# Performance work log

Hardware: AMD Instinct MI355X
Metric: run time of the kernel (lower is better)

## Reference

```python
import functools
import jax, jax.numpy as jnp
from jax import lax

D_MODEL = 1024
BATCH = 4
SEQ = 4096
DEPTH = 1
DEC_BATCH = 128
DEC_SEQ = 4
PAST_LEN = 2048

HEAD_DIM = 64
WINDOWS = (128, 512, 2048)
DILATIONS = (1, 4, 16)
N_GROUPS = 3
HEADS_PER_GROUP = 4
N_HEADS = N_GROUPS * HEADS_PER_GROUP
ATTN_WIDTH = N_HEADS * HEAD_DIM
ATTN_OUT_WIDTH = HEADS_PER_GROUP * HEAD_DIM
ATTN_SCALE = HEAD_DIM ** -0.5
ROT_DIM = HEAD_DIM // 4
ROPE_THETA = 500000.0
CONV_CH = D_MODEL // 2
CONV_WIDTH = 31
D_FF = 256 * ((8 * D_MODEL // 3 + 255) // 256)
NORM_EPS = 1e-6
IN_SPLITS = (CONV_CH, 2 * CONV_CH, 2 * CONV_CH + ATTN_WIDTH, 2 * CONV_CH + 2 * ATTN_WIDTH, 2 * CONV_CH + 3 * ATTN_WIDTH)
IN_WIDTH = 2 * CONV_CH + 3 * ATTN_WIDTH + 2 * D_MODEL


def rmsnorm(x, g):
    xf = x.astype(jnp.float32)
    y = xf * lax.rsqrt(jnp.mean(xf * xf, axis=-1, keepdims=True) + NORM_EPS)
    return (y * g.astype(jnp.float32)).astype(x.dtype)


def swiglu_ffn(x, w_in, w_out):
    gate, up = jnp.split(x @ w_in, 2, axis=-1)
    return (jax.nn.silu(gate) * up) @ w_out


def rotary(x, pos):
    half = ROT_DIM // 2
    inv = jnp.float32(ROPE_THETA) ** (-jnp.arange(half, dtype=jnp.float32) * (2.0 / ROT_DIM))
    ang = pos.astype(jnp.float32)[:, None] * inv[None, :]
    cos = jnp.cos(ang)[:, None, :]
    sin = jnp.sin(ang)[:, None, :]
    xf = x.astype(jnp.float32)
    x1 = xf[..., :half]
    x2 = xf[..., half:ROT_DIM]
    out = jnp.concatenate([x1 * cos - x2 * sin, x2 * cos + x1 * sin, xf[..., ROT_DIM:]], axis=-1)
    return out.astype(x.dtype)


def mix_project(h, pos, w_in, b_gate, q_norm, k_norm):
    u_a, u_b, q, k, v, gates = jnp.split(h @ w_in, list(IN_SPLITS), axis=-1)
    u = u_a * jax.nn.sigmoid(u_b)
    shp = h.shape[:-1] + (N_HEADS, HEAD_DIM)
    q = rotary(rmsnorm(q.reshape(shp), q_norm), pos)
    k = rotary(rmsnorm(k.reshape(shp), k_norm), pos)
    v = v.reshape(shp)
    gates = jax.nn.sigmoid((gates + b_gate).astype(jnp.float32)).astype(h.dtype)
    return u, q, k, v, gates


def conv_branch(conv_in, conv_w, conv_b, ln_g, ln_b, w_conv_out):
    y = lax.conv_general_dilated(conv_in, conv_w[:, None, :], window_strides=(1,), padding="VALID",
                                 dimension_numbers=("NWC", "WIO", "NWC"), feature_group_count=CONV_CH) + conv_b
    yf = y.astype(jnp.float32)
    mu = jnp.mean(yf, axis=-1, keepdims=True)
    var = jnp.mean(jnp.square(yf - mu), axis=-1, keepdims=True)
    yn = ((yf - mu) * lax.rsqrt(var + NORM_EPS) * ln_g.astype(jnp.float32) + ln_b.astype(jnp.float32)).astype(y.dtype)
    return jax.nn.silu(yn) @ w_conv_out


def _with_prev_block(xb):
    prev = jnp.concatenate([jnp.zeros_like(xb[:, :1]), xb[:, :-1]], axis=1)
    return jnp.concatenate([prev, xb], axis=2)


def _band_scores(q, k, window, dil):
    b, tp, h, e = q.shape
    blk = window // dil
    nb = tp // window
    qb = q.reshape(b, nb, blk, dil, h, e)
    kb = _with_prev_block(k.reshape(b, nb, blk, dil, h, e))
    s = jnp.einsum("bnidhe,bnjdhe->bnidhj", qb, kb).astype(jnp.float32) * ATTN_SCALE
    i = jnp.arange(blk)[:, None]
    j = jnp.arange(2 * blk)[None, :]
    n = jnp.arange(nb)[:, None, None]
    rel = i + blk - j
    valid = (rel >= 0) & (rel <= blk) & (n * blk + j - blk >= 0)
    s = jnp.where(valid[None, :, :, None, None, :], s, -jnp.inf)
    return s.reshape(b, tp, h, 2 * blk)


def _band_values(p, v, window, dil):
    b, tp, h, e = v.shape
    blk = window // dil
    nb = tp // window
    vb = _with_prev_block(v.reshape(b, nb, blk, dil, h, e))
    pb = p.reshape(b, nb, blk, dil, h, 2 * blk).astype(v.dtype)
    return jnp.einsum("bnidhj,bnjdhe->bnidhe", pb, vb).reshape(b, tp, h, e)


def dilated_attention_prompt(q, k, v):
    b, t = q.shape[:2]
    w_max = max(WINDOWS)
    tp = -(-t // w_max) * w_max
    pad = ((0, 0), (0, tp - t), (0, 0), (0, 0))
    q, k, v = jnp.pad(q, pad), jnp.pad(k, pad), jnp.pad(v, pad)
    groups = list(zip(WINDOWS, DILATIONS))
    scores = [_band_scores(q[:, :, g * HEADS_PER_GROUP:(g + 1) * HEADS_PER_GROUP],
                           k[:, :, g * HEADS_PER_GROUP:(g + 1) * HEADS_PER_GROUP], w, d)
              for g, (w, d) in enumerate(groups)]
    p = jax.nn.softmax(jnp.concatenate(scores, axis=-1), axis=-1)
    outs = []
    off = 0
    for g, (w, d) in enumerate(groups):
        nk = scores[g].shape[-1]
        outs.append(_band_values(p[..., off:off + nk], v[:, :, g * HEADS_PER_GROUP:(g + 1) * HEADS_PER_GROUP], w, d))
        off += nk
    out = functools.reduce(jnp.add, outs)
    return out[:, :t].reshape(b, t, ATTN_OUT_WIDTH)


def dilated_attention_sample(q, k_full, v_full):
    b, s_len = q.shape[:2]
    scores, vals = [], []
    for g, (w, d) in enumerate(zip(WINDOWS, DILATIONS)):
        kf, vf = k_full[g], v_full[g]
        past = kf.shape[1] - s_len
        nk = w // d + 1
        idx = past + jnp.arange(s_len)[:, None] - d * jnp.arange(nk)[None, :]
        valid = idx >= 0
        idxc = jnp.maximum(idx, 0)
        kg = jnp.take(kf, idxc, axis=1)
        vals.append(jnp.take(vf, idxc, axis=1))
        sc = jnp.einsum("bshe,bsjhe->bshj", q[:, :, g * HEADS_PER_GROUP:(g + 1) * HEADS_PER_GROUP], kg)
        sc = sc.astype(jnp.float32) * ATTN_SCALE
        scores.append(jnp.where(valid[None, :, None, :], sc, -jnp.inf))
    p = jax.nn.softmax(jnp.concatenate(scores, axis=-1), axis=-1)
    outs = []
    off = 0
    for g in range(N_GROUPS):
        nk = scores[g].shape[-1]
        outs.append(jnp.einsum("bshj,bsjhe->bshe", p[..., off:off + nk].astype(vals[g].dtype), vals[g]))
        off += nk
    out = functools.reduce(jnp.add, outs)
    return out.reshape(b, s_len, ATTN_OUT_WIDTH)


def merge_branches(a, b_attn, gates, w_attn_out, w_out):
    g_a, g_b = jnp.split(gates, 2, axis=-1)
    return (g_a * a + g_b * (b_attn @ w_attn_out)) @ w_out


def setup_inputs(seed: int = 0) -> dict:
    key = jax.random.key(seed)
    ks = iter(jax.random.split(key, 40))
    nrm = lambda shape, scale: scale * jax.random.normal(next(ks), shape, jnp.float32)
    gain = lambda shape: 1.0 + nrm(shape, 0.02)
    L = DEPTH
    lens = [min(w, PAST_LEN) for w in WINDOWS]
    cshape = lambda n: (L, DEC_BATCH, n, HEADS_PER_GROUP, HEAD_DIM)
    return {
        "x_prompt": nrm((BATCH, SEQ, D_MODEL), 1.0),
        "x_sample": nrm((DEC_BATCH, DEC_SEQ, D_MODEL), 1.0),
        "cache_k_w128": nrm(cshape(lens[0]), 1.0),
        "cache_v_w128": nrm(cshape(lens[0]), 1.0),
        "cache_k_w512": nrm(cshape(lens[1]), 1.0),
        "cache_v_w512": nrm(cshape(lens[1]), 1.0),
        "cache_k_w2048": nrm(cshape(lens[2]), 1.0),
        "cache_v_w2048": nrm(cshape(lens[2]), 1.0),
        "state_conv": nrm((L, DEC_BATCH, CONV_WIDTH - 1, CONV_CH), 0.5),
        "ffn1_norm": gain((L, D_MODEL)),
        "ffn1_w_in": nrm((L, D_MODEL, 2 * D_FF), D_MODEL ** -0.5),
        "ffn1_w_out": nrm((L, D_FF, D_MODEL), D_FF ** -0.5),
        "mix_norm": gain((L, D_MODEL)),
        "w_in": nrm((L, D_MODEL, IN_WIDTH), D_MODEL ** -0.5),
        "b_gate": nrm((L, 2 * D_MODEL), 0.02),
        "q_norm": gain((L, N_HEADS, HEAD_DIM)),
        "k_norm": gain((L, N_HEADS, HEAD_DIM)),
        "conv_w": nrm((L, CONV_WIDTH, CONV_CH), CONV_WIDTH ** -0.5),
        "conv_b": nrm((L, CONV_CH), 0.02),
        "conv_ln_g": gain((L, CONV_CH)),
        "conv_ln_b": nrm((L, CONV_CH), 0.02),
        "w_conv_out": nrm((L, CONV_CH, D_MODEL), CONV_CH ** -0.5),
        "w_attn_out": nrm((L, ATTN_OUT_WIDTH, D_MODEL), ATTN_OUT_WIDTH ** -0.5),
        "w_out": nrm((L, D_MODEL, D_MODEL), D_MODEL ** -0.5),
        "ffn2_norm": gain((L, D_MODEL)),
        "ffn2_w_in": nrm((L, D_MODEL, 2 * D_FF), D_MODEL ** -0.5),
        "ffn2_w_out": nrm((L, D_FF, D_MODEL), D_FF ** -0.5),
    }


def reference(x_prompt, x_sample, cache_k_w128, cache_v_w128, cache_k_w512, cache_v_w512, cache_k_w2048, cache_v_w2048,
              state_conv, ffn1_norm, ffn1_w_in, ffn1_w_out, mix_norm, w_in, b_gate, q_norm, k_norm, conv_w, conv_b,
              conv_ln_g, conv_ln_b, w_conv_out, w_attn_out, w_out, ffn2_norm, ffn2_w_in, ffn2_w_out):
    t = x_prompt.shape[1]
    s_len = x_sample.shape[1]
    pos_p = jnp.arange(t)
    pos_s = PAST_LEN + jnp.arange(s_len)
    cache_k = (cache_k_w128, cache_k_w512, cache_k_w2048)
    cache_v = (cache_v_w128, cache_v_w512, cache_v_w2048)
    new_k_p = [[] for _ in range(N_GROUPS)]
    new_v_p = [[] for _ in range(N_GROUPS)]
    new_k_s = [[] for _ in range(N_GROUPS)]
    new_v_s = [[] for _ in range(N_GROUPS)]
    new_conv_p, new_conv_s = [], []
    xp, xs = x_prompt, x_sample
    for l in range(DEPTH):
        xp = xp + 0.5 * swiglu_ffn(rmsnorm(xp, ffn1_norm[l]), ffn1_w_in[l], ffn1_w_out[l])
        xs = xs + 0.5 * swiglu_ffn(rmsnorm(xs, ffn1_norm[l]), ffn1_w_in[l], ffn1_w_out[l])
        hp = rmsnorm(xp, mix_norm[l])
        hs = rmsnorm(xs, mix_norm[l])
        up, qp, kp, vp, gp = mix_project(hp, pos_p, w_in[l], b_gate[l], q_norm[l], k_norm[l])
        us, qs, ks, vs, gs = mix_project(hs, pos_s, w_in[l], b_gate[l], q_norm[l], k_norm[l])
        conv_in_p = jnp.concatenate([jnp.zeros((up.shape[0], CONV_WIDTH - 1, CONV_CH), up.dtype), up], axis=1)
        conv_in_s = jnp.concatenate([state_conv[l].astype(us.dtype), us], axis=1)
        a_p = conv_branch(conv_in_p, conv_w[l], conv_b[l], conv_ln_g[l], conv_ln_b[l], w_conv_out[l])
        a_s = conv_branch(conv_in_s, conv_w[l], conv_b[l], conv_ln_g[l], conv_ln_b[l], w_conv_out[l])
        new_conv_p.append(conv_in_p[:, -(CONV_WIDTH - 1):])
        new_conv_s.append(conv_in_s[:, -(CONV_WIDTH - 1):])
        b_p = dilated_attention_prompt(qp, kp, vp)
        k_full, v_full = [], []
        for g, w in enumerate(WINDOWS):
            hsl = slice(g * HEADS_PER_GROUP, (g + 1) * HEADS_PER_GROUP)
            kf = jnp.concatenate([cache_k[g][l].astype(ks.dtype), ks[:, :, hsl]], axis=1)
            vf = jnp.concatenate([cache_v[g][l].astype(vs.dtype), vs[:, :, hsl]], axis=1)
            k_full.append(kf)
            v_full.append(vf)
            keep_p = min(w, t)
            keep_s = min(w, PAST_LEN + s_len)
            new_k_p[g].append(kp[:, t - keep_p:, hsl])
            new_v_p[g].append(vp[:, t - keep_p:, hsl])
            new_k_s[g].append(kf[:, kf.shape[1] - keep_s:])
            new_v_s[g].append(vf[:, vf.shape[1] - keep_s:])
        b_s = dilated_attention_sample(qs, k_full, v_full)
        xp = xp + merge_branches(a_p, b_p, gp, w_attn_out[l], w_out[l])
        xs = xs + merge_branches(a_s, b_s, gs, w_attn_out[l], w_out[l])
        xp = xp + 0.5 * swiglu_ffn(rmsnorm(xp, ffn2_norm[l]), ffn2_w_in[l], ffn2_w_out[l])
        xs = xs + 0.5 * swiglu_ffn(rmsnorm(xs, ffn2_norm[l]), ffn2_w_in[l], ffn2_w_out[l])
    return (xp, xs,
            jnp.stack(new_k_p[0]), jnp.stack(new_v_p[0]), jnp.stack(new_k_p[1]), jnp.stack(new_v_p[1]),
# ... rest of the reference not shown
```

## Files before the change

### kernel.hip

```cpp
#include <hip/hip_runtime.h>
#include <cstdio>
#include <cstdint>
namespace pg8 {
#define PG8_LAS __attribute__((address_space(3)))
typedef unsigned short bf16_t;
typedef short bf16x8 __attribute__((ext_vector_type(8)));
typedef float f32x4 __attribute__((ext_vector_type(4)));
typedef unsigned u32x4 __attribute__((ext_vector_type(4)));
constexpr int BM = 256, BK = 64, HALF = 128, HTB = HALF * BK * 2  , STAGE_BYTES = 8 * HTB, NXCD = 8, WGM = 8;

__host__ __device__ __forceinline__ int lds_byte(int r, int c) { const int st = (r >> 4) * 2 + (c >> 5), rr = r & 15, cc = c & 31, ob = rr * 64 + cc * 2; return st * 1024 + (ob ^ (((ob >> 9) & 1) << 5)); }
__host__ __device__ __forceinline__ void stage_rc(int b, int& R, int& C) { const int st = b / 1024, sb = b % 1024, swz = sb ^ (((sb >> 9) & 1) << 5); R = (st >> 1) * 16 + swz / 64; C = (st & 1) * 32 + (swz % 64) / 2; }
__host__ __device__ __forceinline__ int perm32(int rho) { const int n = rho >> 4, i = rho & 15; return 8 * (i >> 2) + 4 * n + (i & 3); }

struct Unit { int pm, pn; };
struct Gemm { const bf16_t* A; const bf16_t* Bt; int M, N, K; };

struct StaticOrder {
    int nM, nN, nwg, G, c;
    __host__ __device__ void init(int M, int N, int G_, int c_) { nM = M / BM; nN = N / BM; nwg = nM * nN; G = G_; c = c_; }
    __host__ __device__ bool next(int i, Unit& u) const {
        const long L = (long)i * G + c; if (L >= nwg) return false;
        int wgid = (int)L; { const int q = nwg / NXCD, r = nwg % NXCD, xcd = wgid % NXCD, off = wgid / NXCD; wgid = (xcd < r ? xcd * (q + 1) : r * (q + 1) + (xcd - r) * q) + off; }
        const int nig = WGM * nN, gid = wgid / nig, fm = gid * WGM, gsz = (nM - fm) < WGM ? (nM - fm) : WGM;
// ... 281 lines not shown
        PG8_STAGE(PG8_SB(0, 0), cB, voffB); PG8_STAGE(PG8_SB(0, 1), cB + hstep, voffB); PG8_STAGE(PG8_SA(0, 0), cA, voffA); PG8_STAGE(PG8_SA(0, 1), cA + hstep, voffA);
        if (wr == 1) PG8_BAR;
        PG8_WAIT_V(2); PG8_BAR;
        PG8_STAGE(PG8_SB(1, 0), cB + kstep, voffB); PG8_STAGE(PG8_SA(1, 0), cA + kstep, voffA); PG8_STAGE(PG8_SB(1, 1), cB + hstep + kstep, voffB);
        PG8_WAIT_V(6); PG8_BAR;
    } else {
        PG8_STAGE(PG8_SB(0, 0), cB, voffB); PG8_STAGE(PG8_SA(0, 0), cA, voffA); PG8_STAGE(PG8_SB(0, 1), cB + hstep, voffB); PG8_STAGE(PG8_SA(0, 1), cA + hstep, voffA);
        if (wr == 1) PG8_BAR;
        PG8_WAIT_V(4); PG8_BAR;
        PG8_STAGE(PG8_SB(1, 0), cB + kstep, voffB); PG8_STAGE(PG8_SA(1, 0), cA + kstep, voffA); PG8_STAGE(PG8_SB(1, 1), cB + hstep + kstep, voffB);
        PG8_WAIT_V(6); PG8_BAR;
    }
    for (;;) {
        const bool has_next = S.next(ui + 1, nxt);
        const char* nA = has_next ? (const char*)g.A + (size_t)nxt.pm * tstep : cA; const char* nB = has_next ? (const char*)g.Bt + (size_t)nxt.pn * tstep : cB;
        for (int t = 0; t < nt; t += 2) {
            const bool last = (t == nt - 2);
            const char* a1 = cA + (size_t)(t + 1) * kstep;
            const char* a2 = last ? nA : cA + (size_t)(t + 2) * kstep; const char* b2 = last ? nB : cB + (size_t)(t + 2) * kstep;
            const char* a3 = a2 + kstep; const char* b3 = b2 + kstep;
            if (last && has_next) S.a_ready(nxt);
            if constexpr (SP2) {
            PG8_LDB(B0, 0, 0); PG8_LDB(B1, 0, 1); PG8_SCHED; PG8_LDA(At, 0, 0); PG8_STAGE(PG8_SA(1, 1), a1 + hstep, voffA);
            PG8_WAIT_V(8); PG8_WAIT_L(0); PG8_BAR; PG8_MMA(0, 0, At, B0); PG8_MMA(0, 1, At, B1); PG8_BAR; PG8_SCHED;
            PG8_LDA(At, 0, 1); PG8_STAGE(PG8_SB(0, 0), b2, voffB); PG8_STAGE(PG8_SB(0, 1), b2 + hstep, voffB); PG8_STAGE(PG8_SA(0, 0), a2, voffA);
            PG8_WAIT_V(8); PG8_WAIT_L(0); PG8_BAR; PG8_MMA(1, 0, At, B0); PG8_MMA(1, 1, At, B1); PG8_BAR; PG8_SCHED;
            PG8_LDB(B0, 1, 0); PG8_LDB(B1, 1, 1); PG8_SCHED; PG8_LDA(At, 1, 0); PG8_STAGE(PG8_SA(0, 1), a2 + hstep, voffA);
            PG8_WAIT_V(8); PG8_WAIT_L(0); PG8_BAR; PG8_MMA(0, 0, At, B0); PG8_MMA(0, 1, At, B1); PG8_BAR; PG8_SCHED;
            PG8_LDA(At, 1, 1); PG8_STAGE(PG8_SB(1, 0), b3, voffB); PG8_STAGE(PG8_SB(1, 1), b3 + hstep, voffB); PG8_STAGE(PG8_SA(1, 0), a3, voffA);
            PG8_WAIT_V(8); PG8_WAIT_L(0); PG8_BAR; PG8_MMA(1, 0, At, B0); PG8_MMA(1, 1, At, B1); PG8_BAR; PG8_SCHED;
            } else {
            PG8_LDB(B0, 0, 0); PG8_SCHED; PG8_LDA(At, 0, 0); PG8_STAGE(PG8_SA(1, 1), a1 + hstep, voffA);
            PG8_WAIT_L(8); PG8_BAR; PG8_WAIT_L(0); PG8_MMA(0, 0, At, B0); PG8_BAR; PG8_SCHED;
            PG8_LDB(B1, 0, 1); PG8_STAGE(PG8_SB(0, 0), b2, voffB);
            PG8_BAR; PG8_WAIT_L(0); PG8_MMA(0, 1, At, B1); PG8_BAR;
            PG8_LDA(At, 0, 1); PG8_STAGE(PG8_SA(0, 0), a2, voffA);
            PG8_BAR; PG8_WAIT_L(0); PG8_MMA(1, 0, At, B0); PG8_BAR; PG8_SCHED;
            PG8_STAGE(PG8_SB(0, 1), b2 + hstep, voffB);
            PG8_WAIT_V(6); PG8_BAR; PG8_MMA(1, 1, At, B1); PG8_BAR;
            PG8_LDB(B0, 1, 0); PG8_SCHED; PG8_LDA(At, 1, 0); PG8_STAGE(PG8_SA(0, 1), a2 + hstep, voffA);
            PG8_WAIT_L(8); PG8_BAR; PG8_WAIT_L(0); PG8_MMA(0, 0, At, B0); PG8_BAR; PG8_SCHED;
            PG8_LDB(B1, 1, 1); PG8_STAGE(PG8_SB(1, 0), b3, voffB);
            PG8_BAR; PG8_WAIT_L(0); PG8_MMA(0, 1, At, B1); PG8_BAR;
            PG8_LDA(At, 1, 1); PG8_STAGE(PG8_SA(1, 0), a3, voffA);
            PG8_BAR; PG8_WAIT_L(0); PG8_MMA(1, 0, At, B0); PG8_BAR; PG8_SCHED;
            PG8_STAGE(PG8_SB(1, 1), b3 + hstep, voffB);
            PG8_WAIT_V(6); PG8_BAR; PG8_MMA(1, 1, At, B1); PG8_BAR;
            }
        }
        if constexpr (ALIGN_EPI) { if (wr == 0) PG8_BAR; }
        if constexpr (!Epi::AFTER_DRAIN) { E(acc, cur, wr, wc, fr, fq); S.done(cur); }
        if (!has_next) break;
#pragma unroll
        for (int a = 0; a < 2; ++a)
#pragma unroll
            for (int b = 0; b < 2; ++b)
#pragma unroll
                for (int m = 0; m < 4; ++m)
#pragma unroll
                    for (int n = 0; n < 2; ++n) acc[a][b][m][n] = (f32x4){0.f, 0.f, 0.f, 0.f};
        cur = nxt; cA = nA; cB = nB; ++ui;
        if constexpr (ALIGN_EPI) { if (wr == 1) PG8_BAR; }
    }
    PG8_WAIT_V(0);
    if constexpr (!ALIGN_EPI) { if (wr == 0) PG8_BAR; }
    PG8_BAR;
    if constexpr (Epi::AFTER_DRAIN) { E.fused(acc, cur, wr, wc, fr, fq, lds, wid, lane); S.done(cur); }
#undef PG8_SA
#undef PG8_SB
#undef PG8_STAGE
#undef PG8_LDA
#undef PG8_LDB
#undef PG8_MMA
#undef PG8_WAIT_V
#undef PG8_WAIT_L
#undef PG8_BAR
#undef PG8_SCHED
}
}

#ifndef MK_N_LAUNCHES
#define MK_N_LAUNCHES 1
#endif
constexpr int N_PHASES = 11;
constexpr int TP = 16384, TS = 512, T = TP + TS, D = 1024, FF = 2816, NIN = 5376;
#define GAS __attribute__((address_space(1)))
#define LAS __attribute__((address_space(3)))
typedef unsigned short bf16;
typedef float f32x4 __attribute__((ext_vector_type(4)));
typedef float f32x16 __attribute__((ext_vector_type(16)));
typedef short bf16x8 __attribute__((ext_vector_type(8)));
typedef unsigned v4u __attribute__((ext_vector_type(4)));
typedef unsigned v2u __attribute__((ext_vector_type(2)));

constexpr size_t al256(size_t x) { return (x + 255) & ~(size_t)255; }
constexpr size_t WS_BAR = 0, WS_CTL = 16384, WS_BAR_BYTES = 32768;
constexpr size_t WS_RSS0 = WS_BAR_BYTES, WS_RSS1 = WS_RSS0 + al256((size_t)T * 4), WS_RSS2 = WS_RSS1 + al256((size_t)T * 4);
constexpr size_t WS_ROT = WS_RSS2 + al256((size_t)T * 4);
constexpr size_t WS_QKN = WS_ROT + al256((size_t)4100 * 16 * 4);
constexpr size_t WS_W1 = WS_QKN + al256((size_t)1536 * 4);
constexpr size_t WS_W2 = WS_W1 + (size_t)2 * FF * D * 2;
constexpr size_t WS_W3 = WS_W2 + (size_t)D * FF * 2;
constexpr size_t WS_W4A = WS_W3 + (size_t)NIN * D * 2;
constexpr size_t WS_W4B = WS_W4A + (size_t)D * 512 * 2;
constexpr size_t WS_W5 = WS_W4B + (size_t)D * 256 * 2;
constexpr size_t WS_W6 = WS_W5 + (size_t)D * D * 2;
constexpr size_t WS_W7 = WS_W6 + (size_t)2 * FF * D * 2;
constexpr size_t WS_XB = WS_W7 + (size_t)D * FF * 2;
constexpr size_t WS_ACT = WS_XB + (size_t)T * D * 2;
constexpr size_t WS_X1 = WS_ACT + (size_t)T * FF * 2;
constexpr size_t WS_X1B = WS_X1 + (size_t)T * D * 4;
constexpr size_t WS_U = WS_X1B + (size_t)T * D * 2;
constexpr size_t WS_Q = WS_U + (size_t)T * 512 * 2;
constexpr size_t WS_K = WS_Q + (size_t)T * 768 * 2;
constexpr size_t WS_V = WS_K + (size_t)T * 768 * 2;
constexpr size_t WS_G = WS_V + (size_t)T * 768 * 2;
constexpr size_t WS_CONVF = WS_G + (size_t)T * 2048 * 2;
constexpr size_t WS_OG = WS_CONVF + (size_t)T * 512 * 2;
constexpr size_t WS_ML = WS_OG + (size_t)3 * T * 256 * 2;
constexpr size_t WS_BATT = WS_ML + (size_t)3 * T * 8 * 4;
constexpr size_t WS_TMP = WS_BATT + (size_t)T * 256 * 2;
constexpr size_t WS_MIX = WS_TMP + (size_t)T * D * 4;
constexpr size_t WS_X2 = WS_MIX + (size_t)T * D * 2;
constexpr size_t WS_X2B = WS_X2 + (size_t)T * D * 4;
constexpr size_t WS_END = WS_X2B + (size_t)T * D * 2;

constexpr size_t O_CP = 22806528, O_KS0 = 22867968, O_CS = 199028736;

constexpr int LDS_BYTES = 131072 + 1024;

__device__ __forceinline__ unsigned f2bf(float f) { unsigned u = __builtin_bit_cast(unsigned, f); return (u + 0x7fffu + ((u >> 16) & 1u)) >> 16; }
__device__ __forceinline__ unsigned pk2(float lo, float hi) { return f2bf(lo) | (f2bf(hi) << 16); }
__device__ __forceinline__ float bf2f_g(unsigned short h) { return __builtin_bit_cast(float, (unsigned)h << 16); }
__device__ __forceinline__ float bfl(unsigned w) { return __builtin_bit_cast(float, w << 16); }
__device__ __forceinline__ float bfh(unsigned w) { return __builtin_bit_cast(float, w & 0xffff0000u); }
__device__ __forceinline__ float wave_sum(float v) {
#pragma unroll
    for (int o = 1; o < 64; o <<= 1) v += __shfl_xor(v, o);
    return v;
}

struct Args { const float* in[27]; float* out; unsigned char* ws; int ph_lo, ph_hi; };

__device__ __forceinline__ int perm32(int rho) { const int n = rho >> 4, i = rho & 15; return 8 * (i >> 2) + 4 * n + (i & 3); }
template <int MAP> __device__ __forceinline__ int src_col(int nd) {
    if (MAP == 0) return (nd & ~31) + perm32(nd & 31);
    const int pn = nd >> 8, w = nd & 255, bj = w >> 7, rem = w & 127, wc = rem >> 5, slot = rem & 31;
    if (MAP == 1) return bj * FF + pn * 128 + wc * 32 + perm32(slot);
    if (pn < 4) return bj * 512 + pn * 128 + wc * 32 + perm32(slot);
    if (pn < 13) {
        int dim;
        if (pn < 10 && bj == 0) { const int fq = (slot & 15) >> 2, n = slot >> 4, e = slot & 3; dim = fq < 2 ? 4 * fq + 8 * n + e : 8 * fq + 4 * n + e; }
        else dim = 32 * bj + perm32(slot);
        return 1024 + (pn - 4) * 256 + wc * 64 + dim;
    }
    return 3328 + (pn - 13) * 256 + bj * 128 + wc * 32 + perm32(slot);
}
template <int MAP> __device__ __forceinline__ void p0_transpose_item(const float* W, int K, int Ns, int Nd, bf16* WT, const float* gain, LAS float* scr, int item, int lane) {
    const int nblk = Nd / 32, kb = item / nblk, nb = item % nblk, k0 = 64 * kb, n0 = 32 * nb;
    const int sc = src_col<MAP>(n0 + (lane & 31));
    float tv[32];
#pragma unroll
    for (int i = 0; i < 32; ++i) { const int kk = 2 * i + (lane >> 5); tv[i] = __builtin_nontemporal_load(W + (size_t)(k0 + kk) * Ns + sc); }
    if (gain) {
#pragma unroll
        for (int i = 0; i < 32; ++i) tv[i] *= gain[k0 + 2 * i + (lane >> 5)]; }
#pragma unroll
// ... 208 lines not shown
        float sc[16]; float cm = -INFINITY;
#pragma unroll
        for (int jj = 0; jj < 16; ++jj) { float t = (kk[jj][0] * q[0] + kk[jj][1] * q[1]) + (kk[jj][2] * q[2] + kk[jj][3] * q[3]);
            t += __shfl_xor(t, 1); t += __shfl_xor(t, 2); t += __shfl_xor(t, 4); t += __shfl_xor(t, 8);
            sc[jj] = (j0 + jj < jend) ? t : -INFINITY; cm = fmaxf(cm, sc[jj]); }
        const float mn = fmaxf(m, cm), scale = __builtin_amdgcn_exp2f(m - mn);
        l *= scale; o[0] *= scale; o[1] *= scale; o[2] *= scale; o[3] *= scale;
#pragma unroll
        for (int jj = 0; jj < 16; ++jj) { const float p = __builtin_amdgcn_exp2f(sc[jj] - mn); l += p; o[0] += p * vv[jj][0]; o[1] += p * vv[jj][1]; o[2] += p * vv[jj][2]; o[3] += p * vv[jj][3]; }
        m = mn;
    }
    LAS float* P = (LAS float*)lds;
    if (half) { LAS float* pp = P + (w * 64 + lane) * 6; pp[0] = m; pp[1] = l; pp[2] = o[0]; pp[3] = o[1]; pp[4] = o[2]; pp[5] = o[3]; }
    __syncthreads();
    if (!half) { const LAS float* pp = P + ((w + 1) * 64 + lane) * 6; const float m1 = pp[0], l1 = pp[1];
        const float M = fmaxf(m, m1), a0 = __builtin_amdgcn_exp2f(m - M), a1 = __builtin_amdgcn_exp2f(m1 - M);
        const float lt = a0 * l + a1 * l1, inv = 1.f / lt;
        v2u w2; w2.x = pk2((a0 * o[0] + a1 * pp[2]) * inv, (a0 * o[1] + a1 * pp[3]) * inv); w2.y = pk2((a0 * o[2] + a1 * pp[4]) * inv, (a0 * o[3] + a1 * pp[5]) * inv);
        *(v2u*)(OG + ((size_t)g * T + row) * 256 + head * 64 + dl) = w2;
        if ((lane & 15) == 0) { float* ml = ML + (((size_t)g * T + row) * 4 + head) * 2; ml[0] = M; ml[1] = lt; } }
}
template <int NTOK, bool SAMPLE> __device__ __forceinline__ void conv_unit(const Args& a, LAS unsigned char* lds, const bf16* U, bf16* CONVF, const float (&cw)[31], int unit, int tid) {
    const int c = tid; float win[NTOK + 30];
    size_t row0; const unsigned vo2 = (unsigned)c * 2u, vo4 = (unsigned)c * 4u;
    if (!SAMPLE) { row0 = (size_t)unit * NTOK; const int t0 = (int)(row0 & 4095); const char* ub = (const char*)(U + row0 * 512);
#pragma unroll
        for (int jr = 0; jr < NTOK + 30; ++jr) { const int t = t0 - 30 + jr; win[jr] = (t >= 0) ? bf2f_g(*(const unsigned short*)(ub + (jr - 30) * 1024 + vo2)) : 0.f; } }
    else { row0 = (size_t)TP + (size_t)unit * 4; const char* st = (const char*)(a.in[8] + (size_t)unit * 30 * 512); const char* ub = (const char*)(U + row0 * 512);
#pragma unroll
        for (int jr = 0; jr < 30; ++jr) win[jr] = *(const float*)(st + jr * 2048 + vo4);
#pragma unroll
        for (int jr = 0; jr < NTOK; ++jr) win[30 + jr] = bf2f_g(*(const unsigned short*)(ub + jr * 1024 + vo2)); }
    const float cb = *(const float*)((const char*)a.in[18] + vo4);
    LAS float* yb = (LAS float*)lds;
    __syncthreads();
#pragma unroll
    for (int t = 0; t < NTOK; ++t) { float y = cb;
#pragma unroll
        for (int j = 0; j < 31; ++j) y += cw[j] * win[t + j];
        yb[t * 512 + c] = y; }
    __syncthreads();
    const int w = tid >> 6, lane = tid & 63;
    constexpr int TPW = (NTOK + 7) / 8;
#pragma unroll
    for (int tt = 0; tt < TPW; ++tt) { const int t = w * TPW + tt;
        if (t < NTOK) {
            float y[8]; float s = 0.f;
#pragma unroll
            for (int i = 0; i < 8; ++i) { y[i] = yb[t * 512 + lane + 64 * i]; s += y[i]; }
            const float mu = wave_sum(s) * (1.f / 512.f); float q = 0.f;
#pragma unroll
            for (int i = 0; i < 8; ++i) { y[i] -= mu; q += y[i] * y[i]; }
            const float rstd = __builtin_amdgcn_rsqf(wave_sum(q) * (1.f / 512.f) + 1e-6f);
#pragma unroll
            for (int i = 0; i < 8; ++i) { const int cc = lane + 64 * i; const float z = y[i] * rstd * *(const float*)((const char*)a.in[19] + i * 256 + (unsigned)lane * 4u) + *(const float*)((const char*)a.in[20] + i * 256 + (unsigned)lane * 4u);
                const float sw = z * __builtin_amdgcn_rcpf(1.f + __builtin_amdgcn_exp2f(-1.4426950408889634f * z));
                CONVF[(row0 + t) * 512 + cc] = (bf16)f2bf(sw); }
        }
    }
}

__device__ __forceinline__ void combine_groups(const bf16* OG, const float* ML, bf16* BATT, size_t row_lo, size_t row_hi, size_t gtid, size_t nthr) {
    for (size_t i = row_lo * 32 + gtid; i < row_hi * 32; i += nthr) {
        const size_t row = i >> 5; const int c8 = (int)(i & 31), h = c8 >> 3;
        float mg[3], lg[3]; v4u og[3];
#pragma unroll
        for (int g = 0; g < 3; ++g) { const float* ml = ML + (((size_t)g * T + row) * 4 + h) * 2; mg[g] = ml[0]; lg[g] = ml[1]; og[g] = *(const v4u*)(OG + ((size_t)g * T + row) * 256 + c8 * 8); }
        const float M = fmaxf(mg[0], fmaxf(mg[1], mg[2]));
        float wg[3], ws = 0.f;
#pragma unroll
        for (int g = 0; g < 3; ++g) { wg[g] = __builtin_amdgcn_exp2f(mg[g] - M) * lg[g]; ws += wg[g]; }
        const float inv = 1.f / ws; float o[8];
#pragma unroll
        for (int e = 0; e < 8; ++e) o[e] = 0.f;
#pragma unroll
        for (int g = 0; g < 3; ++g) { const float wn = wg[g] * inv;
#pragma unroll
            for (int e = 0; e < 4; ++e) { o[2 * e] += wn * bfl(og[g][e]); o[2 * e + 1] += wn * bfh(og[g][e]); } }
        v4u w; w.x = pk2(o[0], o[1]); w.y = pk2(o[2], o[3]); w.z = pk2(o[4], o[5]); w.w = pk2(o[6], o[7]);
        *(v4u*)(BATT + row * 256 + c8 * 8) = w;
    }
}

#define XB_TMO      128
#define XB_XCNT(j)  (256  + 64 * (j))
#define XB_XSUB(j)  (1280 + 64 * (j))
#define XB_XGEN(j)  (2304 + 64 * (j))
#define XB_TOP      3328
#define XB_TOPGEN   3392
#define XCD_BAR_WORDS 3456
#define XB_SPIN_CAP (1u << 18)

__device__ __forceinline__ unsigned xb_ld(unsigned* p)              { return __hip_atomic_load(p, __ATOMIC_RELAXED, __HIP_MEMORY_SCOPE_AGENT); }
__device__ __forceinline__ unsigned xb_add(unsigned* p, unsigned v) { return __hip_atomic_fetch_add(p, v, __ATOMIC_RELAXED, __HIP_MEMORY_SCOPE_AGENT); }
__device__ __forceinline__ unsigned xb_xcc_id() { return (unsigned)__builtin_amdgcn_s_getreg((3 << 11) | 20) & 0xFu; }
#define XB_SPIN(cond, bar) do { unsigned _sp = 0; while (cond) { __builtin_amdgcn_s_sleep(1); \
    if ((++_sp & 255u) == 0u) { if (xb_ld(&(bar)[XB_TMO])) break; if (_sp > XB_SPIN_CAP) { atomicAdd(&(bar)[XB_TMO], 1u); break; } } } } while (0)

struct XcdBarrier {
    unsigned* bar; unsigned x;
    volatile LAS unsigned* st;
};

__device__ __forceinline__ XcdBarrier xcd_barrier_post(unsigned* bar, volatile LAS unsigned* st) {
    XcdBarrier b; b.bar = bar; b.x = xb_xcc_id(); b.st = st;
    if (threadIdx.x == 0) (void)xb_add(&bar[XB_XCNT(b.x)], 1u);
    return b;
}
__device__ __forceinline__ void xcd_barrier_complete(unsigned* bar, unsigned x, unsigned& nloc, unsigned& nx) {
    const unsigned G = gridDim.x * gridDim.y * gridDim.z;
    unsigned sum, cnt, mine, sp = 0u;
    for (;;) {
        sum = 0u; cnt = 0u; mine = 0u;
#pragma unroll
        for (unsigned j = 0; j < 16; ++j) { const unsigned c = xb_ld(&bar[XB_XCNT(j)]); sum += c; cnt += (c > 0u) ? 1u : 0u; mine = (j == x) ? c : mine; }
        if (sum == G) break;
        __builtin_amdgcn_s_sleep(1);
        if ((++sp & 255u) == 0u) { if (xb_ld(&bar[XB_TMO])) break; if (sp > XB_SPIN_CAP) { atomicAdd(&bar[XB_TMO], 1u); break; } }
    }
    nloc = mine > 0u ? mine : 1u; nx = cnt > 0u ? cnt : 1u;
}

__device__ __forceinline__ void xcd_barrier(const XcdBarrier& b) {
    asm volatile("s_waitcnt vmcnt(0)" ::: "memory");
    __syncthreads();
    if (threadIdx.x == 0) {
        unsigned* bar = b.bar;
        __builtin_amdgcn_s_waitcnt(0);
        unsigned nloc = b.st[0], nx = b.st[1];
        if (nloc == 0u) { xcd_barrier_complete(bar, b.x, nloc, nx); b.st[0] = nloc; b.st[1] = nx; }
        const unsigned old = xb_add(&bar[XB_XSUB(b.x)], 1u);
        const unsigned gen = old / nloc;
        if (old + 1u == (gen + 1u) * nloc) {
            __builtin_amdgcn_fence(__ATOMIC_RELEASE, "agent");
            asm volatile("s_waitcnt vmcnt(0)" ::: "memory");
            const unsigned og = xb_add(&bar[XB_TOP], 1u);
            const unsigned tg = og / nx;
            if (og + 1u == (tg + 1u) * nx) xb_add(&bar[XB_TOPGEN], 1u);
            else XB_SPIN(xb_ld(&bar[XB_TOPGEN]) == tg, bar);
            __builtin_amdgcn_fence(__ATOMIC_ACQUIRE, "agent");
            xb_add(&bar[XB_XGEN(b.x)], 1u);
            asm volatile("s_waitcnt vmcnt(0)" ::: "memory");
        } else {
            XB_SPIN(xb_ld(&bar[XB_XGEN(b.x)]) == gen, bar);
            __builtin_amdgcn_fence(__ATOMIC_ACQUIRE, "agent");
            asm volatile("s_waitcnt vmcnt(0)" ::: "memory");
        }
    }
    __syncthreads();
}
__global__ void __launch_bounds__(512, 2) mk_fwd(Args args) {
    extern __shared__ __attribute__((aligned(16))) unsigned char lds_raw[];
    LAS unsigned char* lds = (LAS unsigned char*)lds_raw;
    const int tid = threadIdx.x, G = gridDim.x, bid = blockIdx.x;
    unsigned char* ws = args.ws;
    const int lo = args.ph_lo, hi = args.ph_hi;
#define IN(k) (lo <= (k) && (k) < hi)
#define SEAM(k) do { if (IN(k) && IN((k) + 1)) { xcd_barrier(bar); } } while (0)
    volatile LAS unsigned* MISC = (volatile LAS unsigned*)(lds + 131072);
    if (tid < 64) MISC[tid] = 0u;
    __syncthreads();
    unsigned* fctl = (unsigned*)(ws + WS_CTL);
    XcdBarrier bar; bar.bar = (unsigned*)(ws + WS_BAR); bar.x = 0; bar.st = nullptr;
    if (hi - lo > 1) bar = xcd_barrier_post((unsigned*)(ws + WS_BAR), MISC + 8);
    float* rss0 = (float*)(ws + WS_RSS0); float* rss1 = (float*)(ws + WS_RSS1); float* rss2 = (float*)(ws + WS_RSS2);
    bf16* XB = (bf16*)(ws + WS_XB); bf16* ACT = (bf16*)(ws + WS_ACT); float* X1 = (float*)(ws + WS_X1); bf16* X1B = (bf16*)(ws + WS_X1B);
    bf16* Ub = (bf16*)(ws + WS_U); bf16* Qb = (bf16*)(ws + WS_Q); bf16* Kb = (bf16*)(ws + WS_K); bf16* Vb = (bf16*)(ws + WS_V); bf16* Gb = (bf16*)(ws + WS_G);
    bf16* CONVF = (bf16*)(ws + WS_CONVF); bf16* OG = (bf16*)(ws + WS_OG); float* ML = (float*)(ws + WS_ML); bf16* BATT = (bf16*)(ws + WS_BATT);
    bf16* TMP = (bf16*)(ws + WS_TMP); bf16* MIX = (bf16*)(ws + WS_MIX); float* X2 = (float*)(ws + WS_X2); bf16* X2B = (bf16*)(ws + WS_X2B);

    if (IN(0)) { p0_prologue(args, lds, G, bid, tid); }
    SEAM(0);
    const bf16* W1 = (const bf16*)(ws + WS_W1); const bf16* W2 = (const bf16*)(ws + WS_W2); const bf16* W3 = (const bf16*)(ws + WS_W3); const bf16* W4A = (const bf16*)(ws + WS_W4A);
    const bf16* W4B = (const bf16*)(ws + WS_W4B); const bf16* W5 = (const bf16*)(ws + WS_W5); const bf16* W6 = (const bf16*)(ws + WS_W6); const bf16* W7 = (const bf16*)(ws + WS_W7);
#define GEMM(EPI, Aop, Bop, Nn, Kk, nM_, pmoff, Gs, cs, Eobj) do { pg8::Gemm g_{Aop, Bop, T, Nn, Kk}; pg8::SubOrder S_; S_.init(nM_, (Nn) / 256, pmoff, Gs, cs); \
        pg8::gemm_phase<EPI, pg8::SubOrder, true, true>(lds, g_, S_, Eobj); } while (0)
    if (IN(1)) {
        pg8::EpiSwiGLU E{rss0, ACT};
        GEMM(pg8::EpiSwiGLU, XB, W1, 2 * FF, D, 64, 0, G - 12, bid < G - 12 ? bid : -1, E);
        GEMM(pg8::EpiSwiGLU, XB, W1, 2 * FF, D, 2, 64, 44, bid - 192, E);
        filler(args, fctl, 1, units_of(64 * 22, G - 12, bid < G - 12 ? bid : -1) + units_of(44, 44, bid - 192), 64 * 22 + 44, MISC, tid);
    }
    SEAM(1);
    if (IN(2)) {
        pg8::EpiResid<true> E{args.in[0], args.in[1] - (size_t)TP * D, X1, X1B, rss1, 0.5f};
        GEMM(pg8::EpiResid<true>, ACT, W2, D, FF, 64, 0, G, bid, E);
    }
    SEAM(2);
    if (IN(3)) {
        { pg8::EpiIn E{rss1, Ub, Qb, Gb, args.in[14], (const float*)(ws + WS_QKN), (const float*)(ws + WS_ROT), args.out};
          GEMM(pg8::EpiIn, X1B, W3, NIN, D, 64, 0, G - 24, bid < G - 24 ? bid : -1, E); }
        { pg8::EpiResid<true> E{args.in[0], args.in[1] - (size_t)TP * D, X1, X1B, rss1, 0.5f};
          GEMM(pg8::EpiResid<true>, ACT, W2, D, FF, 2, 64, 8, bid - (G - 8), E); }
        filler(args, fctl, 3, units_of(64 * 21, G - 24, bid < G - 24 ? bid : -1) + units_of(8, 8, bid - (G - 8)), 64 * 21 + 8, MISC, tid);
    }
    SEAM(3);
    if (IN(4)) {
        { pg8::EpiIn E{rss1, Ub, Qb, Gb, args.in[14], (const float*)(ws + WS_QKN), (const float*)(ws + WS_ROT), args.out};
          GEMM(pg8::EpiIn, X1B, W3, NIN, D, 2, 64, 42, bid, E); }
        int it = 0; unsigned id = grab(fctl + 64 * 20, MISC, it, tid);
        {
            v4u kv[6], vv[6]; AttnU cur = attn_decode(id < 768u ? (int)id : 0);
            if (id < 768u) attn_load(cur, Kb, Vb, tid, kv, vv);
            while (id < 768u) {
                __syncthreads();
                attn_write(lds, tid, kv, vv);
                __syncthreads();
                bf16x8 qf[4]; attn_qload(cur, Qb, tid, qf);
                const unsigned nid = grab(fctl + 64 * 20, MISC, it, tid);
                const AttnU nxt = attn_decode(nid < 768u ? (int)nid : 0);
                if (nid < 768u) attn_load(nxt, Kb, Vb, tid, kv, vv);
                attn_compute(lds, cur, qf, OG, ML, tid);
                cur = nxt; id = nid;
            }
        }
        {   float cw[31];
#pragma unroll
            for (int j = 0; j < 31; ++j) cw[j] = *(const float*)((const char*)args.in[17] + j * 2048 + (unsigned)tid * 4u);
            while (id < 768u + 512u) { conv_unit<32, false>(args, lds, Ub, CONVF, cw, (int)id - 768, tid); id = grab(fctl + 64 * 20, MISC, it, tid); }
        }
    }
    SEAM(4);
    if (IN(5)) {
        combine_groups(OG, ML, BATT, 0, TP, (size_t)bid * 512 + tid, (size_t)G * 512);
        __syncthreads();
        { pg8::EpiGateA E{Gb, TMP}; GEMM(pg8::EpiGateA, CONVF, W4A, D, 512, 64, 0, G, bid, E); }
        int it = 0; int tq = tid; asm volatile("" : "+v"(tq));
        for (;;) { const unsigned id = grab(fctl + 64 * 21, MISC, it, tq); if (id >= 512u) break;
            if (id < 384u) attn_sample_g12(args, lds, Qb, Kb, Vb, OG, ML, (int)(id / 3u), (int)(id % 3u), tq);
            else { float cw[31];
#pragma unroll
                for (int j = 0; j < 31; ++j) cw[j] = *(const float*)((const char*)args.in[17] + j * 2048 + (unsigned)tq * 4u);
                conv_unit<4, true>(args, lds, Ub, CONVF, cw, (int)id - 384, tq); } }
    }
    SEAM(5);
    if (IN(6)) {
        { pg8::EpiGateB E{Gb, TMP, MIX}; GEMM(pg8::EpiGateB, BATT, W4B, D, 256, 64, 0, G, bid, E); }
        combine_groups(OG, ML, BATT, TP, T, (size_t)bid * 512 + tid, (size_t)G * 512);
        __syncthreads();
        { pg8::EpiGateA E{Gb, TMP}; GEMM(pg8::EpiGateA, CONVF, W4A, D, 512, 2, 64, 8, bid, E); }
        filler(args, fctl, 6, 1u + units_of(8, 8, bid), 256 + 8, MISC, tid);
    }
    SEAM(6);
    if (IN(7)) {
        { pg8::EpiResid<true> E{X1, X1, X2, X2B, rss2, 1.0f}; GEMM(pg8::EpiResid<true>, MIX, W5, D, D, 64, 0, G, bid, E); }
        { pg8::EpiGateB E{Gb, TMP, MIX}; GEMM(pg8::EpiGateB, BATT, W4B, D, 256, 2, 64, 8, bid, E); }
        filler(args, fctl, 7, 1u + units_of(8, 8, bid), 256 + 8, MISC, tid);
    }
    SEAM(7);
    if (IN(8)) {
        { pg8::EpiSwiGLU E{rss2, ACT}; GEMM(pg8::EpiSwiGLU, X2B, W6, 2 * FF, D, 64, 0, G - 20, bid < G - 20 ? bid : -1, E); }
        { pg8::EpiResid<true> E{X1, X1, X2, X2B, rss2, 1.0f}; GEMM(pg8::EpiResid<true>, MIX, W5, D, D, 2, 64, 8, bid - (G - 8), E); }
        if (bid >= G - 20) {
            unsigned* cnt = fctl + 64 * 24;
            if (bid >= G - 8) { __threadfence(); __syncthreads(); if (tid == 0) __hip_atomic_fetch_add(cnt, 1u, __ATOMIC_RELEASE, __HIP_MEMORY_SCOPE_AGENT); }
            if (tid == 0) { unsigned sp = 0; while (__hip_atomic_load(cnt, __ATOMIC_ACQUIRE, __HIP_MEMORY_SCOPE_AGENT) < 8u) { __builtin_amdgcn_s_sleep(8); if (++sp > (1u << 22)) break; } }
            __syncthreads(); __threadfence();
            pg8::EpiSwiGLU E{rss2, ACT}; GEMM(pg8::EpiSwiGLU, X2B, W6, 2 * FF, D, 2, 64, 20, bid - (G - 20), E);
        }
        filler(args, fctl, 8, units_of(64 * 22, G - 20, bid < G - 20 ? bid : -1) + units_of(8, 8, bid - (G - 8)) + units_of(44, 20, bid - (G - 20)), 64 * 22 + 8 + 44, MISC, tid);
    }
    SEAM(8);
    if (IN(9)) {
        pg8::EpiResid<false> E{X2, X2, args.out, nullptr, nullptr, 0.5f};
        GEMM(pg8::EpiResid<false>, ACT, W7, D, FF, 64, 0, G, bid, E);
    }
    SEAM(9);
    if (IN(10)) {
        { pg8::EpiResid<false> E{X2, X2, args.out, nullptr, nullptr, 0.5f}; GEMM(pg8::EpiResid<false>, ACT, W7, D, FF, 2, 64, 8, bid, E); }
        filler(args, fctl, 10, 0u, 0u, MISC, tid);
    }
#undef IN
#undef SEAM
}

extern "C" void kernel_launch(void* const* d_in, const int* in_sizes, int n_in, void* d_out, int out_size, void* d_ws, size_t ws_size, hipStream_t stream) {
    static int grid = 0;
    if (grid == 0) {
        int dev = 0, cus = 0, per_cu = 0;
        if (n_in != 27 || ws_size < WS_END) { fprintf(stderr, "kernel_launch: unexpected n_in %d / ws %zu (need %zu)\n", n_in, ws_size, (size_t)WS_END); grid = -1; return; }
        (void)hipGetDevice(&dev);
        (void)hipDeviceGetAttribute(&cus, hipDeviceAttributeMultiprocessorCount, dev);
        if (hipFuncSetAttribute((const void*)mk_fwd, hipFuncAttributeMaxDynamicSharedMemorySize, LDS_BYTES) != hipSuccess) { fprintf(stderr, "kernel_launch: hipFuncSetAttribute failed\n"); grid = -1; return; }
        if (hipOccupancyMaxActiveBlocksPerMultiprocessor(&per_cu, (const void*)mk_fwd, 512, LDS_BYTES) != hipSuccess || per_cu < 1) { fprintf(stderr, "kernel_launch: occupancy query failed (%d)\n", per_cu); per_cu = 1; }
        (void)hipGetLastError();
        grid = cus;
        fprintf(stderr, "kernel_launch: cus %d per_cu %d grid %d\n", cus, per_cu, grid);
    }
    if (grid < 0) return;
    Args a{};
    for (int i = 0; i < 27; ++i) a.in[i] = (const float*)d_in[i];
    a.out = (float*)d_out; a.ws = (unsigned char*)d_ws;
    if (hipMemsetAsync((char*)d_ws + WS_BAR, 0, WS_BAR_BYTES, stream) != hipSuccess) { fprintf(stderr, "kernel_launch: memset failed\n"); return; }
#if MK_N_LAUNCHES == 1
    a.ph_lo = 0; a.ph_hi = N_PHASES;
    hipLaunchKernelGGL(mk_fwd, dim3(grid), dim3(512), LDS_BYTES, stream, a);
#else
    for (int p = 0; p < N_PHASES; ++p) { a.ph_lo = p; a.ph_hi = p + 1; hipLaunchKernelGGL(mk_fwd, dim3(grid), dim3(512), LDS_BYTES, stream, a); }
#endif
}
```

Measured before the change: 1.375 ms.

## Reschedule decode-group tail work across phases and drop one grid-wide seam

Restructures the persistent megakernel's phase schedule. The number of grid-wide phases drops from 11 to 10. The sample-group attention and tail conv units move into the phase-4 work queue. The small sample-group GEMM chain (gate A, gate B, output projection) now runs on a dedicated subset of 8 blocks, linked by local counter-based subseams while the main prompt GEMMs proceed. Several filler calls are removed, and the final W7 GEMM is split so half the grid runs it while other blocks finish the sample SwiGLU. The aim is to cut global barrier count and idle tail time, at the cost of more complex cross-block dependencies and possible load imbalance on the subset blocks.

```diff
diff --git a/kernel.hip b/kernel.hip
--- a/kernel.hip
+++ b/kernel.hip
@@ -387,7 +387,7 @@
 #ifndef MK_N_LAUNCHES
 #define MK_N_LAUNCHES 1
 #endif
-constexpr int N_PHASES = 11;
+constexpr int N_PHASES = 10;
 constexpr int TP = 16384, TS = 512, T = TP + TS, D = 1024, FF = 2816, NIN = 5376;
 #define GAS __attribute__((address_space(1)))
 #define LAS __attribute__((address_space(3)))
@@ -762,6 +762,11 @@
     }
 }
 
+__device__ __forceinline__ void subseam(unsigned* cnt, unsigned n, bool produce, int tid) {
+    if (produce) { __threadfence(); __syncthreads(); if (tid == 0) __hip_atomic_fetch_add(cnt, 1u, __ATOMIC_RELEASE, __HIP_MEMORY_SCOPE_AGENT); }
+    if (tid == 0) { unsigned sp = 0; while (__hip_atomic_load(cnt, __ATOMIC_ACQUIRE, __HIP_MEMORY_SCOPE_AGENT) < n) { __builtin_amdgcn_s_sleep(8); if (++sp > (1u << 22)) break; } }
+    __syncthreads(); __threadfence();
+}
 #define XB_TMO      128
 #define XB_XCNT(j)  (256  + 64 * (j))
 #define XB_XSUB(j)  (1280 + 64 * (j))
@@ -859,7 +864,6 @@
         pg8::EpiSwiGLU E{rss0, ACT};
         GEMM(pg8::EpiSwiGLU, XB, W1, 2 * FF, D, 64, 0, G - 12, bid < G - 12 ? bid : -1, E);
         GEMM(pg8::EpiSwiGLU, XB, W1, 2 * FF, D, 2, 64, 44, bid - 192, E);
-        filler(args, fctl, 1, units_of(64 * 22, G - 12, bid < G - 12 ? bid : -1) + units_of(44, 44, bid - 192), 64 * 22 + 44, MISC, tid);
     }
     SEAM(1);
     if (IN(2)) {
@@ -872,24 +876,30 @@
           GEMM(pg8::EpiIn, X1B, W3, NIN, D, 64, 0, G - 24, bid < G - 24 ? bid : -1, E); }
         { pg8::EpiResid<true> E{args.in[0], args.in[1] - (size_t)TP * D, X1, X1B, rss1, 0.5f};
           GEMM(pg8::EpiResid<true>, ACT, W2, D, FF, 2, 64, 8, bid - (G - 8), E); }
-        filler(args, fctl, 3, units_of(64 * 21, G - 24, bid < G - 24 ? bid : -1) + units_of(8, 8, bid - (G - 8)), 64 * 21 + 8, MISC, tid);
+        if (bid >= G - 24) {
+            unsigned* cnt = fctl + 64 * 26;
+            if (bid >= G - 8) { __threadfence(); __syncthreads(); if (tid == 0) __hip_atomic_fetch_add(cnt, 1u, __ATOMIC_RELEASE, __HIP_MEMORY_SCOPE_AGENT); }
+            if (tid == 0) { unsigned sp = 0; while (__hip_atomic_load(cnt, __ATOMIC_ACQUIRE, __HIP_MEMORY_SCOPE_AGENT) < 8u) { __builtin_amdgcn_s_sleep(8); if (++sp > (1u << 22)) break; } }
+            __syncthreads(); __threadfence();
+            pg8::EpiIn E{rss1, Ub, Qb, Gb, args.in[14], (const float*)(ws + WS_QKN), (const float*)(ws + WS_ROT), args.out};
+            GEMM(pg8::EpiIn, X1B, W3, NIN, D, 2, 64, 24, bid - (G - 24), E);
+        }
     }
     SEAM(3);
     if (IN(4)) {
-        { pg8::EpiIn E{rss1, Ub, Qb, Gb, args.in[14], (const float*)(ws + WS_QKN), (const float*)(ws + WS_ROT), args.out};
-          GEMM(pg8::EpiIn, X1B, W3, NIN, D, 2, 64, 42, bid, E); }
         int it = 0; unsigned id = grab(fctl + 64 * 20, MISC, it, tid);
+        while (id < 384u) { attn_sample_g12(args, lds, Qb, Kb, Vb, OG, ML, (int)(id / 3u), (int)(id % 3u), tid); id = grab(fctl + 64 * 20, MISC, it, tid); }
         {
-            v4u kv[6], vv[6]; AttnU cur = attn_decode(id < 768u ? (int)id : 0);
-            if (id < 768u) attn_load(cur, Kb, Vb, tid, kv, vv);
-            while (id < 768u) {
+            v4u kv[6], vv[6]; AttnU cur = attn_decode(id < 1152u ? (int)id - 384 : 0);
+            if (id < 1152u) attn_load(cur, Kb, Vb, tid, kv, vv);
+            while (id < 1152u) {
                 __syncthreads();
                 attn_write(lds, tid, kv, vv);
                 __syncthreads();
                 bf16x8 qf[4]; attn_qload(cur, Qb, tid, qf);
                 const unsigned nid = grab(fctl + 64 * 20, MISC, it, tid);
-                const AttnU nxt = attn_decode(nid < 768u ? (int)nid : 0);
-                if (nid < 768u) attn_load(nxt, Kb, Vb, tid, kv, vv);
+                const AttnU nxt = attn_decode(nid < 1152u ? (int)nid - 384 : 0);
+                if (nid < 1152u) attn_load(nxt, Kb, Vb, tid, kv, vv);
                 attn_compute(lds, cur, qf, OG, ML, tid);
                 cur = nxt; id = nid;
             }
@@ -897,7 +907,8 @@
         {   float cw[31];
 #pragma unroll
             for (int j = 0; j < 31; ++j) cw[j] = *(const float*)((const char*)args.in[17] + j * 2048 + (unsigned)tid * 4u);
-            while (id < 768u + 512u) { conv_unit<32, false>(args, lds, Ub, CONVF, cw, (int)id - 768, tid); id = grab(fctl + 64 * 20, MISC, it, tid); }
+            while (id < 1664u) { conv_unit<32, false>(args, lds, Ub, CONVF, cw, (int)id - 1152, tid); id = grab(fctl + 64 * 20, MISC, it, tid); }
+            while (id < 1792u) { conv_unit<4, true>(args, lds, Ub, CONVF, cw, (int)id - 1664, tid); id = grab(fctl + 64 * 20, MISC, it, tid); }
         }
     }
     SEAM(4);
@@ -905,49 +916,36 @@
         combine_groups(OG, ML, BATT, 0, TP, (size_t)bid * 512 + tid, (size_t)G * 512);
         __syncthreads();
         { pg8::EpiGateA E{Gb, TMP}; GEMM(pg8::EpiGateA, CONVF, W4A, D, 512, 64, 0, G, bid, E); }
-        int it = 0; int tq = tid; asm volatile("" : "+v"(tq));
-        for (;;) { const unsigned id = grab(fctl + 64 * 21, MISC, it, tq); if (id >= 512u) break;
-            if (id < 384u) attn_sample_g12(args, lds, Qb, Kb, Vb, OG, ML, (int)(id / 3u), (int)(id % 3u), tq);
-            else { float cw[31];
-#pragma unroll
-                for (int j = 0; j < 31; ++j) cw[j] = *(const float*)((const char*)args.in[17] + j * 2048 + (unsigned)tq * 4u);
-                conv_unit<4, true>(args, lds, Ub, CONVF, cw, (int)id - 384, tq); } }
     }
     SEAM(5);
     if (IN(6)) {
-        { pg8::EpiGateB E{Gb, TMP, MIX}; GEMM(pg8::EpiGateB, BATT, W4B, D, 256, 64, 0, G, bid, E); }
-        combine_groups(OG, ML, BATT, TP, T, (size_t)bid * 512 + tid, (size_t)G * 512);
-        __syncthreads();
-        { pg8::EpiGateA E{Gb, TMP}; GEMM(pg8::EpiGateA, CONVF, W4A, D, 512, 2, 64, 8, bid, E); }
-        filler(args, fctl, 6, 1u + units_of(8, 8, bid), 256 + 8, MISC, tid);
+        pg8::EpiGateB E{Gb, TMP, MIX}; GEMM(pg8::EpiGateB, BATT, W4B, D, 256, 64, 0, G, bid, E);
     }
     SEAM(6);
     if (IN(7)) {
-        { pg8::EpiResid<true> E{X1, X1, X2, X2B, rss2, 1.0f}; GEMM(pg8::EpiResid<true>, MIX, W5, D, D, 64, 0, G, bid, E); }
-        { pg8::EpiGateB E{Gb, TMP, MIX}; GEMM(pg8::EpiGateB, BATT, W4B, D, 256, 2, 64, 8, bid, E); }
-        filler(args, fctl, 7, 1u + units_of(8, 8, bid), 256 + 8, MISC, tid);
+        pg8::EpiResid<true> E{X1, X1, X2, X2B, rss2, 1.0f}; GEMM(pg8::EpiResid<true>, MIX, W5, D, D, 64, 0, G, bid, E);
     }
     SEAM(7);
     if (IN(8)) {
-        { pg8::EpiSwiGLU E{rss2, ACT}; GEMM(pg8::EpiSwiGLU, X2B, W6, 2 * FF, D, 64, 0, G - 20, bid < G - 20 ? bid : -1, E); }
-        { pg8::EpiResid<true> E{X1, X1, X2, X2B, rss2, 1.0f}; GEMM(pg8::EpiResid<true>, MIX, W5, D, D, 2, 64, 8, bid - (G - 8), E); }
-        if (bid >= G - 20) {
-            unsigned* cnt = fctl + 64 * 24;
-            if (bid >= G - 8) { __threadfence(); __syncthreads(); if (tid == 0) __hip_atomic_fetch_add(cnt, 1u, __ATOMIC_RELEASE, __HIP_MEMORY_SCOPE_AGENT); }
-            if (tid == 0) { unsigned sp = 0; while (__hip_atomic_load(cnt, __ATOMIC_ACQUIRE, __HIP_MEMORY_SCOPE_AGENT) < 8u) { __builtin_amdgcn_s_sleep(8); if (++sp > (1u << 22)) break; } }
-            __syncthreads(); __threadfence();
-            pg8::EpiSwiGLU E{rss2, ACT}; GEMM(pg8::EpiSwiGLU, X2B, W6, 2 * FF, D, 2, 64, 20, bid - (G - 20), E);
+        { pg8::EpiSwiGLU E{rss2, ACT}; GEMM(pg8::EpiSwiGLU, X2B, W6, 2 * FF, D, 64, 0, G - 8, bid < G - 8 ? bid : -1, E); }
+        if (bid >= G - 8) { const int sb = bid - (G - 8);
+            combine_groups(OG, ML, BATT, TP, T, (size_t)sb * 512 + tid, (size_t)8 * 512);
+            { pg8::EpiGateA E{Gb, TMP}; GEMM(pg8::EpiGateA, CONVF, W4A, D, 512, 2, 64, 8, sb, E); }
+            subseam(fctl + 64 * 27, 8u, true, tid);
+            { pg8::EpiGateB E{Gb, TMP, MIX}; GEMM(pg8::EpiGateB, BATT, W4B, D, 256, 2, 64, 8, sb, E); }
+            subseam(fctl + 64 * 28, 8u, true, tid);
+            { pg8::EpiResid<true> E{X1, X1, X2, X2B, rss2, 1.0f}; GEMM(pg8::EpiResid<true>, MIX, W5, D, D, 2, 64, 8, sb, E); }
         }
-        filler(args, fctl, 8, units_of(64 * 22, G - 20, bid < G - 20 ? bid : -1) + units_of(8, 8, bid - (G - 8)) + units_of(44, 20, bid - (G - 20)), 64 * 22 + 8 + 44, MISC, tid);
     }
     SEAM(8);
     if (IN(9)) {
-        pg8::EpiResid<false> E{X2, X2, args.out, nullptr, nullptr, 0.5f};
-        GEMM(pg8::EpiResid<false>, ACT, W7, D, FF, 64, 0, G, bid, E);
-    }
-    SEAM(9);
-    if (IN(10)) {
-        { pg8::EpiResid<false> E{X2, X2, args.out, nullptr, nullptr, 0.5f}; GEMM(pg8::EpiResid<false>, ACT, W7, D, FF, 2, 64, 8, bid, E); }
+        { pg8::EpiResid<false> E{X2, X2, args.out, nullptr, nullptr, 0.5f}; GEMM(pg8::EpiResid<false>, ACT, W7, D, FF, 64, 0, G / 2, bid < G / 2 ? bid : -1, E); }
+        if (bid >= G / 2 && bid < G / 2 + 44) { const int sb = bid - G / 2;
+            { pg8::EpiSwiGLU E{rss2, ACT}; GEMM(pg8::EpiSwiGLU, X2B, W6, 2 * FF, D, 2, 64, 44, sb, E); }
+            if (sb < 8) { subseam(fctl + 64 * 29, 44u, true, tid);
+                pg8::EpiResid<false> E{X2, X2, args.out, nullptr, nullptr, 0.5f}; GEMM(pg8::EpiResid<false>, ACT, W7, D, FF, 2, 64, 8, sb, E); }
+            else { __threadfence(); __syncthreads(); if (tid == 0) __hip_atomic_fetch_add(fctl + 64 * 29, 1u, __ATOMIC_RELEASE, __HIP_MEMORY_SCOPE_AGENT); }
+        }
         filler(args, fctl, 10, 0u, 0u, MISC, tid);
     }
 #undef IN
```

Measured after the change: 1.291 ms. -6.1%, faster.
